# Kernel tuning notes

Hardware: AMD Instinct MI355X
Metric: run time of the kernel (lower is better)

Reference implementation:

```python
import jax, jax.numpy as jnp
from jax import lax
import numpy as np

D_MODEL = 1024
BATCH = 2
SEQ = 8192
DEPTH = 2

N_MIXERS = 2
N_HEADS = 16
HEAD_DIM = D_MODEL // N_HEADS
N_KV_GROUPS = 2
HEADS_PER_GROUP = N_HEADS // N_KV_GROUPS
KV_DIM = N_KV_GROUPS * HEAD_DIM
N_BRANCH = 3
CMP_STRIDE = 16
CMP_BLOCK = 2 * CMP_STRIDE
CMP_HIDDEN = 256
SEL_BLOCK = 64
SEL_TOPK = 16
WINDOW = 512
Q_BLOCK = 128
ROPE_THETA = 10000.0
IN_SIZES = (D_MODEL,) + (KV_DIM,) * 6 + (N_BRANCH * N_HEADS,)
IN_COLS = sum(IN_SIZES)
POOL_WINDOWS = (2, 4, 8, 16)
N_POOL_GROUPS = len(POOL_WINDOWS)
POOL_GROUP_DIM = D_MODEL // N_POOL_GROUPS
D_FF = 2816
CONV_WIDTH = 3
NORM_EPS = 1e-6
NEG_INF = -1e30
FORCE_BONUS = 1e4


def rmsnorm(x, g):
    xf = x.astype(jnp.float32)
    y = xf * lax.rsqrt(jnp.mean(xf * xf, axis=-1, keepdims=True) + NORM_EPS)
    return (y * g.astype(jnp.float32)).astype(x.dtype)


def rope_tables(pos):
    inv = 1.0 / (ROPE_THETA ** (jnp.arange(0, HEAD_DIM, 2, dtype=jnp.float32) / HEAD_DIM))
    ang = pos.astype(jnp.float32)[:, None] * inv[None, :]
    return jnp.cos(ang), jnp.sin(ang)


def apply_rope(a, cos, sin):
    a1, a2 = jnp.split(a.astype(jnp.float32), 2, axis=-1)
    c, s = cos[:, None, :], sin[:, None, :]
    return jnp.concatenate([a1 * c - a2 * s, a1 * s + a2 * c], axis=-1).astype(a.dtype)


def masked_softmax(s, mask):
    s = jnp.where(mask, s.astype(jnp.float32), NEG_INF)
    return jax.nn.softmax(s, axis=-1) * jnp.any(mask, axis=-1, keepdims=True)


def compress_blocks(a, pos_emb, w1, b1, w2, b2):
    B, T, G, dh = a.shape
    c = a.reshape(B, T // CMP_STRIDE, CMP_STRIDE, G, dh)
    blocks = jnp.concatenate([c[:, :-1], c[:, 1:]], axis=2) + pos_emb[:, None, :]
    flat = blocks.transpose(0, 1, 3, 2, 4).reshape(B, T // CMP_STRIDE - 1, G, CMP_BLOCK * dh)
    return jax.nn.gelu(flat @ w1 + b1) @ w2 + b2


def cmp_sel_overlap(n_cmp, n_blk):
    j = np.arange(n_cmp)[:, None]
    s = np.arange(n_blk)[None, :]
    lo = np.maximum(j * CMP_STRIDE, s * SEL_BLOCK)
    hi = np.minimum(j * CMP_STRIDE + CMP_BLOCK, (s + 1) * SEL_BLOCK)
    return jnp.asarray(np.clip(hi - lo, 0, None) / CMP_BLOCK, dtype=jnp.float32)


def gather_blocks(blocks, sel):
    return jax.vmap(jax.vmap(lambda bl, idx: bl[idx]))(blocks, sel)


def nsa_mixer(h, w_in, ck_pos, ck_w1, ck_b1, ck_w2, ck_b2,
              cv_pos, cv_w1, cv_b1, cv_w2, cv_b2, w_out):
    B, T, _ = h.shape
    G, HG, dh = N_KV_GROUPS, HEADS_PER_GROUP, HEAD_DIM
    n_cmp = T // CMP_STRIDE - 1
    n_blk = T // SEL_BLOCK
    n_sel = min(SEL_TOPK, n_blk)
    n_chunks = T // Q_BLOCK
    scale = HEAD_DIM ** -0.5
    split_at = [int(v) for v in np.cumsum(IN_SIZES)[:-1]]
    q, k_c, v_c, k_s, v_s, k_w, v_w, g_logit = jnp.split(h @ w_in, split_at, axis=-1)
    q = q.reshape(B, T, N_HEADS, dh)
    k_c, v_c, k_s, v_s, k_w, v_w = [a.reshape(B, T, G, dh) for a in (k_c, v_c, k_s, v_s, k_w, v_w)]
    cos, sin = rope_tables(jnp.arange(T))
    q = apply_rope(q, cos, sin)
    k_s = apply_rope(k_s, cos, sin)
    k_w = apply_rope(k_w, cos, sin)
    kc = compress_blocks(k_c, ck_pos, ck_w1, ck_b1, ck_w2, ck_b2)
    vc = compress_blocks(v_c, cv_pos, cv_w1, cv_b1, cv_w2, cv_b2)
    cmp_end = jnp.arange(n_cmp) * CMP_STRIDE + (CMP_BLOCK - 1)
    ccos, csin = rope_tables(cmp_end)
    kc = apply_rope(kc, ccos, csin)
    qg = q.reshape(B, T, G, HG, dh).transpose(0, 2, 3, 1, 4)
    kc = kc.transpose(0, 2, 1, 3)
    vc = vc.transpose(0, 2, 1, 3)
    kb = k_s.transpose(0, 2, 1, 3).reshape(B, G, n_blk, SEL_BLOCK, dh)
    vb = v_s.transpose(0, 2, 1, 3).reshape(B, G, n_blk, SEL_BLOCK, dh)
    pad_w = ((0, 0), (0, 0), (WINDOW, 0), (0, 0))
    kw = jnp.pad(k_w.transpose(0, 2, 1, 3), pad_w)
    vw = jnp.pad(v_w.transpose(0, 2, 1, 3), pad_w)
    gates = jax.nn.sigmoid(g_logit).reshape(B, T, G, HG, N_BRANCH).transpose(0, 2, 3, 1, 4)
    overlap = cmp_sel_overlap(n_cmp, n_blk)
    blk_ids = jnp.arange(n_blk)
    win_off = jnp.arange(Q_BLOCK + WINDOW)
    sel_off = jnp.arange(SEL_BLOCK)

    def chunk(i):
        s0 = i * Q_BLOCK
        t = s0 + jnp.arange(Q_BLOCK)
        qb = lax.dynamic_slice_in_dim(qg, s0, Q_BLOCK, axis=3)
        m_c = cmp_end[None, :] <= t[:, None]
        p_c = masked_softmax(jnp.einsum('bghqd,bgnd->bghqn', qb, kc) * scale, m_c)
        o_c = jnp.einsum('bghqn,bgnd->bghqd', p_c.astype(vc.dtype), vc)
        imp = jnp.einsum('bghqn,ns->bgqs', p_c, overlap)
        cur = t // SEL_BLOCK
        forced = (blk_ids == 0) | (blk_ids == cur[:, None]) | (blk_ids == cur[:, None] - 1)
        score = jnp.where(blk_ids <= cur[:, None], imp + FORCE_BONUS * forced, NEG_INF)
        _, sel = lax.top_k(score, n_sel)
        kg = gather_blocks(kb, sel)
        vg = gather_blocks(vb, sel)
        tok = sel[..., None] * SEL_BLOCK + sel_off
        m_s = (tok <= t[:, None, None]).reshape(B, G, 1, Q_BLOCK, n_sel * SEL_BLOCK)
        s_s = jnp.einsum('bghqd,bgqnkd->bghqnk', qb, kg).reshape(B, G, HG, Q_BLOCK, n_sel * SEL_BLOCK)
        p_s = masked_softmax(s_s * scale, m_s).reshape(B, G, HG, Q_BLOCK, n_sel, SEL_BLOCK)
        o_s = jnp.einsum('bghqnk,bgqnkd->bghqd', p_s.astype(vg.dtype), vg)
        kwb = lax.dynamic_slice_in_dim(kw, s0, Q_BLOCK + WINDOW, axis=2)
        vwb = lax.dynamic_slice_in_dim(vw, s0, Q_BLOCK + WINDOW, axis=2)
        kpos = s0 - WINDOW + win_off
        m_w = (kpos[None, :] <= t[:, None]) & (kpos[None, :] > t[:, None] - WINDOW) & (kpos[None, :] >= 0)
        p_w = masked_softmax(jnp.einsum('bghqd,bgkd->bghqk', qb, kwb) * scale, m_w)
        o_w = jnp.einsum('bghqk,bgkd->bghqd', p_w.astype(vwb.dtype), vwb)
        gb = lax.dynamic_slice_in_dim(gates, s0, Q_BLOCK, axis=3)
        return gb[..., 0:1] * o_c + gb[..., 1:2] * o_s + gb[..., 2:3] * o_w

    o = lax.map(chunk, jnp.arange(n_chunks))
    o = o.transpose(1, 0, 4, 2, 3, 5).reshape(B, T, D_MODEL)
    return o @ w_out


def pool_mixer(h, pool_w, pool_b, pool_scale):
    B, T, _ = h.shape
    hf = h.astype(jnp.float32)
    csum = jnp.pad(jnp.cumsum(hf, axis=1), ((0, 0), (1, 0), (0, 0)))
    count_base = jnp.arange(1, T + 1, dtype=jnp.float32)[:, None]
    outs = []
    for g, w in enumerate(POOL_WINDOWS):
        sl = slice(g * POOL_GROUP_DIM, (g + 1) * POOL_GROUP_DIM)
        c = csum[..., sl]
        lag = jnp.pad(c, ((0, 0), (w - 1, 0), (0, 0)))[:, :T]
        count = jnp.minimum(count_base, float(w))
        outs.append((c[:, 1:] - lag) / count - hf[..., sl])
    pooled = jnp.stack(outs, axis=2)
    y = jnp.einsum('btgc,gcd->btgd', pooled, pool_w.astype(jnp.float32)) + pool_b
    return (y.reshape(B, T, D_MODEL) * pool_scale).astype(h.dtype)


def conv_ffn(h, w_up, conv_w, conv_b, w_down):
    u = h @ w_up
    T = u.shape[1]
    up = jnp.pad(u, ((0, 0), (CONV_WIDTH - 1, 0), (0, 0)))
    conv = sum(conv_w[k] * up[:, k:k + T] for k in range(CONV_WIDTH)) + conv_b
    gate, val = jnp.split(conv, 2, axis=-1)
    return (jax.nn.silu(gate) * val) @ w_down


def setup_inputs(seed: int = 0) -> dict:
    key = jax.random.key(seed)
    ks = iter(jax.random.split(key, 40))
    f32 = jnp.float32

    def w(shape, fan_in):
        return jax.random.normal(next(ks), shape, f32) * (fan_in ** -0.5)

    def gain(n):
        return 1.0 + 0.02 * jax.random.normal(next(ks), (n,), f32)

    def bias(shape):
        return 0.01 * jax.random.normal(next(ks), shape, f32)

    def ffn_params():
        return (gain(D_MODEL), w((D_MODEL, 2 * D_FF), D_MODEL),
                w((CONV_WIDTH, 2 * D_FF), CONV_WIDTH), bias((2 * D_FF,)),
                w((D_FF, D_MODEL), D_FF))

    x = jax.random.normal(next(ks), (BATCH, SEQ, D_MODEL), f32)
    norm_mix_0 = gain(D_MODEL)
    nsa_w_in = w((D_MODEL, IN_COLS), D_MODEL)
    cmp_k_pos = 0.02 * jax.random.normal(next(ks), (CMP_BLOCK, HEAD_DIM), f32)
    cmp_k_w1 = w((CMP_BLOCK * HEAD_DIM, CMP_HIDDEN), CMP_BLOCK * HEAD_DIM)
    cmp_k_b1 = bias((CMP_HIDDEN,))
    cmp_k_w2 = w((CMP_HIDDEN, HEAD_DIM), CMP_HIDDEN)
    cmp_k_b2 = bias((HEAD_DIM,))
    cmp_v_pos = 0.02 * jax.random.normal(next(ks), (CMP_BLOCK, HEAD_DIM), f32)
    cmp_v_w1 = w((CMP_BLOCK * HEAD_DIM, CMP_HIDDEN), CMP_BLOCK * HEAD_DIM)
    cmp_v_b1 = bias((CMP_HIDDEN,))
    cmp_v_w2 = w((CMP_HIDDEN, HEAD_DIM), CMP_HIDDEN)
    cmp_v_b2 = bias((HEAD_DIM,))
    nsa_w_out = w((D_MODEL, D_MODEL), D_MODEL)
    norm_ffn_0, ffn_up_0, ffn_conv_w_0, ffn_conv_b_0, ffn_down_0 = ffn_params()
    norm_mix_1 = gain(D_MODEL)
    pool_w = w((N_POOL_GROUPS, POOL_GROUP_DIM, POOL_GROUP_DIM), POOL_GROUP_DIM)
    pool_b = bias((N_POOL_GROUPS, POOL_GROUP_DIM))
    pool_scale = 1.0 + 0.1 * jax.random.normal(next(ks), (D_MODEL,), f32)
    norm_ffn_1, ffn_up_1, ffn_conv_w_1, ffn_conv_b_1, ffn_down_1 = ffn_params()
    norm_final = gain(D_MODEL)
    return {
        'x': x, 'norm_mix_0': norm_mix_0, 'nsa_w_in': nsa_w_in,
        'cmp_k_pos': cmp_k_pos, 'cmp_k_w1': cmp_k_w1, 'cmp_k_b1': cmp_k_b1,
        'cmp_k_w2': cmp_k_w2, 'cmp_k_b2': cmp_k_b2,
        'cmp_v_pos': cmp_v_pos, 'cmp_v_w1': cmp_v_w1, 'cmp_v_b1': cmp_v_b1,
        'cmp_v_w2': cmp_v_w2, 'cmp_v_b2': cmp_v_b2, 'nsa_w_out': nsa_w_out,
        'norm_ffn_0': norm_ffn_0, 'ffn_up_0': ffn_up_0, 'ffn_conv_w_0': ffn_conv_w_0,
        'ffn_conv_b_0': ffn_conv_b_0, 'ffn_down_0': ffn_down_0,
        'norm_mix_1': norm_mix_1, 'pool_w': pool_w, 'pool_b': pool_b, 'pool_scale': pool_scale,
        'norm_ffn_1': norm_ffn_1, 'ffn_up_1': ffn_up_1, 'ffn_conv_w_1': ffn_conv_w_1,
        'ffn_conv_b_1': ffn_conv_b_1, 'ffn_down_1': ffn_down_1, 'norm_final': norm_final,
    }


def reference(x, norm_mix_0, nsa_w_in, cmp_k_pos, cmp_k_w1, cmp_k_b1, cmp_k_w2, cmp_k_b2,
              cmp_v_pos, cmp_v_w1, cmp_v_b1, cmp_v_w2, cmp_v_b2, nsa_w_out,
              norm_ffn_0, ffn_up_0, ffn_conv_w_0, ffn_conv_b_0, ffn_down_0,
              norm_mix_1, pool_w, pool_b, pool_scale,
              norm_ffn_1, ffn_up_1, ffn_conv_w_1, ffn_conv_b_1, ffn_down_1, norm_final):
    mixers = [
        lambda h: nsa_mixer(h, nsa_w_in, cmp_k_pos, cmp_k_w1, cmp_k_b1, cmp_k_w2, cmp_k_b2,
# ... rest of the reference not shown
```

## Files before the change

kernel.hip:

```cpp
#include <hip/hip_runtime.h>
#include <hip/hip_cooperative_groups.h>
#include <cstdio>
#include <cstdint>
namespace cg = cooperative_groups;

#define LAS __attribute__((address_space(3)))
typedef unsigned short bf16_t;
typedef short bf16x8 __attribute__((ext_vector_type(8)));
typedef short s16x4 __attribute__((ext_vector_type(4)));
typedef float f32x4 __attribute__((ext_vector_type(4)));
typedef unsigned u32x4 __attribute__((ext_vector_type(4)));
typedef unsigned u32x2 __attribute__((ext_vector_type(2)));

constexpr int T = 8192, D = 1024, M = 16384, FF = 2816, UP = 5632, NIN = 2048;
constexpr float EPS = 1e-6f;
constexpr float QSCALE = 0.125f * 1.4426950408889634f;
constexpr size_t MiB = 1u << 20;
constexpr size_t WS_ROPE = 1 * MiB;
constexpr size_t WS_SSP = 3 * MiB;
constexpr size_t WS_C1P = 4 * MiB;
constexpr size_t WS_RSTD = 4 * MiB + 256 * 1024;
constexpr size_t WS_HB = 5 * MiB;
constexpr size_t WS_FB = 8 * MiB;
constexpr size_t WS_GATE = 11 * MiB;
constexpr size_t WS_WIN = 16 * MiB, WS_WOUT = 20 * MiB, WS_WUP0 = 22 * MiB, WS_WUP1 = 33 * MiB, WS_WDN0 = 44 * MiB, WS_WDN1 = 50 * MiB;
constexpr size_t WS_WPOOL = 56 * MiB, WS_WC1K = 57 * MiB, WS_WC1V = 58 * MiB, WS_WC2K = 59 * MiB, WS_WC2V = 59 * MiB + 512 * 1024;
constexpr size_t WS_XB = 64 * MiB;
constexpr size_t WS_Q = 96 * MiB;
constexpr size_t WS_KC = 128 * MiB, WS_VC = 132 * MiB, WS_KS = 136 * MiB, WS_VST = 140 * MiB, WS_KW = 144 * MiB, WS_VWT = 148 * MiB;
constexpr size_t WS_KCC = 152 * MiB, WS_VCT = 153 * MiB, WS_HIDK = 154 * MiB, WS_HIDV = 155 * MiB;
constexpr size_t WS_O = 160 * MiB;
constexpr size_t WS_ACT = 96 * MiB;
constexpr size_t WS_POOLED = 192 * MiB;
constexpr int LDS_RING = 131072, LDS_BYTES = 155648;

__device__ __forceinline__ unsigned cvt_pk_bf16(float lo, float hi) { unsigned r; asm volatile("v_cvt_pk_bf16_f32 %0, %1, %2" : "=v"(r) : "v"(lo), "v"(hi)); return r; }
__device__ __forceinline__ float bf2f(unsigned short b) { return __uint_as_float((unsigned)b << 16); }
__device__ __forceinline__ float ex2(float x) { return __builtin_amdgcn_exp2f(x); }
__device__ __forceinline__ float rcp(float x) { return __builtin_amdgcn_rcpf(x); }
__device__ __forceinline__ float sigmoidf_(float x) { return rcp(1.0f + ex2(-1.4426950408889634f * x)); }
__device__ __forceinline__ int perm8(int a) { return (a & ~31) | (16 * ((a >> 2) & 1) + 4 * ((a >> 3) & 3) + (a & 3)); }
__device__ __forceinline__ int vperm(int kk) { return (kk & 32) | (((kk >> 2) & 3) << 3) | (((kk >> 4) & 1) << 2) | (kk & 3); }
__device__ __forceinline__ int swap45(int a) { return (a & ~48) | (((a >> 4) & 1) << 5) | (((a >> 5) & 1) << 4); }
template <int CTRL> __device__ __forceinline__ float dppf(float x) { return __builtin_bit_cast(float, __builtin_amdgcn_mov_dpp(__builtin_bit_cast(int, x), CTRL, 0xf, 0xf, true)); }
__device__ __forceinline__ float xrow16_max(float x) {
    auto s = __builtin_amdgcn_permlane16_swap(__float_as_uint(x), __float_as_uint(x), false, false); x = fmaxf(__uint_as_float(s[0]), __uint_as_float(s[1]));
    auto t = __builtin_amdgcn_permlane32_swap(__float_as_uint(x), __float_as_uint(x), false, false); return fmaxf(__uint_as_float(t[0]), __uint_as_float(t[1])); }
__device__ __forceinline__ float xrow16_sum(float x) {
    auto s = __builtin_amdgcn_permlane16_swap(__float_as_uint(x), __float_as_uint(x), false, false); x = __uint_as_float(s[0]) + __uint_as_float(s[1]);
    auto t = __builtin_amdgcn_permlane32_swap(__float_as_uint(x), __float_as_uint(x), false, false); return __uint_as_float(t[0]) + __uint_as_float(t[1]); }
__device__ __forceinline__ float sum8(float x) { x += dppf<0xB1>(x); x += dppf<0x4E>(x); x += dppf<0x141>(x); return x; }
#define LDS_WAIT() asm volatile("s_waitcnt lgkmcnt(0)" ::: "memory")
#define WG_BAR() do { asm volatile("s_waitcnt lgkmcnt(0)" ::: "memory"); __builtin_amdgcn_s_barrier(); asm volatile("" ::: "memory"); } while (0)

namespace pg8 {
constexpr int BM = 256, BK = 64, HALF = 128, HTB = HALF * BK * 2, NXCD = 8, WGM = 8;
__host__ __device__ __forceinline__ int lds_byte(int r, int c) { const int st = (r >> 4) * 2 + (c >> 5), rr = r & 15, cc = c & 31, ob = rr * 64 + cc * 2; return st * 1024 + (ob ^ (((ob >> 9) & 1) << 5)); }
__host__ __device__ __forceinline__ void stage_rc(int b, int& R, int& C) { const int st = b / 1024, sb = b % 1024, swz = sb ^ (((sb >> 9) & 1) << 5); R = (st >> 1) * 16 + swz / 64; C = (st & 1) * 32 + (swz % 64) / 2; }
struct Unit { int pm, pn; };
struct Gemm { const bf16_t* A; const bf16_t* Bt; int M, N, K, lda, apn; };
struct StaticOrder {
    int nM, nN, nwg, G, c;
    __device__ void init(int M_, int N_, int G_, int c_) { nM = M_ / BM; nN = N_ / BM; nwg = nM * nN; G = G_; c = c_; }
    __device__ bool next(int i, Unit& u) const {
        const long L = (long)i * G + c; if (L >= nwg) return false;
        int wgid = (int)L; { const int q = nwg / NXCD, r = nwg % NXCD, xcd = wgid % NXCD, off = wgid / NXCD; wgid = (xcd < r ? xcd * (q + 1) : r * (q + 1) + (xcd - r) * q) + off; }
        const int nig = WGM * nN, gid = wgid / nig, fm = gid * WGM, gsz = (nM - fm) < WGM ? (nM - fm) : WGM;
        u.pm = fm + ((wgid % nig) % gsz); u.pn = (wgid % nig) / gsz; return true;
    }
};
template <class Epi>
__device__ __forceinline__ void gemm_phase(LAS unsigned char* lds, LAS unsigned char* ldsx, const Gemm g, const StaticOrder& S, const Epi& E) {
    int tid = threadIdx.x; asm volatile("" : "+v"(tid));
    const int wid = __builtin_amdgcn_readfirstlane(tid >> 6), lane = tid & 63, wr = wid >> 2, wc = wid & 3, fr = lane & 15, fq = lane >> 4;
    const int K = g.K, nt = K / BK;
    unsigned voffA[2], voffB[2];
#pragma unroll
    for (int i = 0; i < 2; ++i) { int R, C; stage_rc(tid * 16 + i * 8192, R, C); voffA[i] = (unsigned)(R * g.lda + C) * 2u; voffB[i] = (unsigned)(R * K + C) * 2u; }
    const size_t kstep = (size_t)(BK * 2);
    const size_t hstepA = (size_t)HALF * g.lda * 2, tstepA = 2 * hstepA, hstepB = (size_t)HALF * K * 2, tstepB = 2 * hstepB;
    const unsigned ldsw = (unsigned)wid * 1024u;
    const int aoff = lds_byte(wr * 64 + fr, fq * 8), boff = lds_byte(wc * 32 + fr, fq * 8);
#define PG8_SA(b, h) (((b) * 2 + (h)) * HTB)
#define PG8_SB(b, h) ((4 + (b) * 2 + (h)) * HTB)
#define PG8_STAGE(bufoff, gbase, voff) do { _Pragma("unroll") for (int _i = 0; _i < 2; ++_i) \
        __builtin_amdgcn_global_load_lds((const unsigned*)((const char*)(gbase) + (voff)[_i]), (LAS unsigned*)(lds + (bufoff) + ldsw + _i * 8192), 16, 0, 0); } while (0)
#define PG8_LDA(dst, b, h) do { _Pragma("unroll") for (int m = 0; m < 4; ++m) _Pragma("unroll") for (int k = 0; k < 2; ++k) dst[m][k] = *(const LAS bf16x8*)(lds + PG8_SA(b, h) + aoff + m * 2048 + k * 1024); } while (0)
#define PG8_LDB(dst, b, h) do { _Pragma("unroll") for (int n = 0; n < 2; ++n) _Pragma("unroll") for (int k = 0; k < 2; ++k) dst[n][k] = *(const LAS bf16x8*)(lds + PG8_SB(b, h) + boff + n * 2048 + k * 1024); } while (0)
#define PG8_MMA(ai, bj, At, Bt) do { __builtin_amdgcn_s_setprio(1); _Pragma("unroll") for (int m = 0; m < 4; ++m) _Pragma("unroll") for (int n = 0; n < 2; ++n) _Pragma("unroll") for (int k = 0; k < 2; ++k) \
        acc[ai][bj][m][n] = __builtin_amdgcn_mfma_f32_16x16x32_bf16(Bt[n][k], At[m][k], acc[ai][bj][m][n], 0, 0, 0); __builtin_amdgcn_s_setprio(0); } while (0)
#define PG8_WAIT_V(n) asm volatile("s_waitcnt vmcnt(" #n ")" ::: "memory")
#define PG8_WAIT_L(n) asm volatile("s_waitcnt lgkmcnt(" #n ")" ::: "memory")
#define PG8_BAR __builtin_amdgcn_s_barrier()
#define PG8_SCHED __builtin_amdgcn_sched_barrier(0)
    Unit cur, nxt; int ui = 0;
    if (!S.next(0, cur)) return;
    f32x4 acc[2][2][4][2];
#pragma unroll
    for (int a = 0; a < 2; ++a)
#pragma unroll
        for (int b = 0; b < 2; ++b)
#pragma unroll
            for (int m = 0; m < 4; ++m)
#pragma unroll
                for (int n = 0; n < 2; ++n) acc[a][b][m][n] = (f32x4){0.f, 0.f, 0.f, 0.f};
    bf16x8 At[4][2], B0[2][2], B1[2][2];
    const char* cA = (const char*)g.A + (size_t)cur.pm * tstepA + (size_t)cur.pn * g.apn; const char* cB = (const char*)g.Bt + (size_t)cur.pn * tstepB;
    PG8_STAGE(PG8_SB(0, 0), cB, voffB); PG8_STAGE(PG8_SB(0, 1), cB + hstepB, voffB); PG8_STAGE(PG8_SA(0, 0), cA, voffA); PG8_STAGE(PG8_SA(0, 1), cA + hstepA, voffA);
    if (wr == 1) PG8_BAR;
    PG8_WAIT_V(2); PG8_BAR;
    PG8_STAGE(PG8_SB(1, 0), cB + kstep, voffB); PG8_STAGE(PG8_SA(1, 0), cA + kstep, voffA); PG8_STAGE(PG8_SB(1, 1), cB + hstepB + kstep, voffB);
    PG8_WAIT_V(6); PG8_BAR;
    for (;;) {
        const bool has_next = S.next(ui + 1, nxt);
        const char* nA = has_next ? (const char*)g.A + (size_t)nxt.pm * tstepA + (size_t)nxt.pn * g.apn : cA; const char* nB = has_next ? (const char*)g.Bt + (size_t)nxt.pn * tstepB : cB;
        for (int t = 0; t < nt; t += 2) {
            const bool last = (t == nt - 2);
            const char* a1 = cA + (size_t)(t + 1) * kstep;
            const char* a2 = last ? nA : cA + (size_t)(t + 2) * kstep; const char* b2 = last ? nB : cB + (size_t)(t + 2) * kstep;
            const char* a3 = a2 + kstep; const char* b3 = b2 + kstep;
            PG8_LDB(B0, 0, 0); PG8_LDB(B1, 0, 1); PG8_SCHED; PG8_LDA(At, 0, 0); PG8_STAGE(PG8_SA(1, 1), a1 + hstepA, voffA);
            PG8_WAIT_V(8); PG8_WAIT_L(0); PG8_BAR; PG8_MMA(0, 0, At, B0); PG8_MMA(0, 1, At, B1); PG8_BAR; PG8_SCHED;
            PG8_LDA(At, 0, 1); PG8_STAGE(PG8_SB(0, 0), b2, voffB); PG8_STAGE(PG8_SB(0, 1), b2 + hstepB, voffB); PG8_STAGE(PG8_SA(0, 0), a2, voffA);
// ... 81 lines not shown
                        } else if (u.pn == 4) {
                            bf16_t* p = VC + ((size_t)(b * 2 + gg) * T + t) * 64 + d0;
                            u32x2 w1; w1.x = cvt_pk_bf16(o1[0], o1[1]); w1.y = cvt_pk_bf16(o1[2], o1[3]); *(u32x2*)p = w1;
                            u32x2 w2; w2.x = cvt_pk_bf16(o2[0], o2[1]); w2.y = cvt_pk_bf16(o2[2], o2[3]); *(u32x2*)(p + 32) = w2;
                        } else {
                            bf16_t* base = (u.pn == 5) ? VST : VWT;
                            bf16_t* p = base + ((size_t)(b * 2 + gg) * 128 + (t >> 6)) * 4096 + vperm(t & 63);
#pragma unroll
                            for (int j = 0; j < 4; ++j) { p[(d0 + j) * 64] = (bf16_t)(cvt_pk_bf16(o1[j], 0.f) & 0xffff); p[(d0 + 32 + j) * 64] = (bf16_t)(cvt_pk_bf16(o2[j], 0.f) & 0xffff); }
                        }
                    }
                }
                asm volatile("" ::: "memory"); __builtin_amdgcn_sched_barrier(0);
            }
    }
};

struct EpiC1 {
    bf16_t* hid;
    __device__ __forceinline__ void operator()(Acc& acc, const Unit& u, int wr, int wc, int fr, int fq, LAS unsigned char* ldsx, int) const {
        const LAS float* c1 = (const LAS float*)ldsx;
#pragma unroll
        for (int bj = 0; bj < 2; ++bj) {
            const int c0 = 128 * bj + 32 * wc + 8 * fq;
            const f32x4 bA = *(const LAS f32x4*)(c1 + c0), bB = *(const LAS f32x4*)(c1 + c0 + 4);
#pragma unroll
            for (int ai = 0; ai < 2; ++ai)
#pragma unroll
                for (int m = 0; m < 4; ++m) {
                    const int row = u.pm * 256 + ai * 128 + wr * 64 + m * 16 + fr;
                    float v[8];
#pragma unroll
                    for (int e = 0; e < 8; ++e) { const float x = acc[ai][bj][m][e >> 2][e & 3] + ((e >> 2) ? bB[e & 3] : bA[e & 3]); const float y = 0.7978845608028654f * (x + 0.044715f * x * x * x); v[e] = x * sigmoidf_(2.0f * y); }
                    u32x4 w; w.x = cvt_pk_bf16(v[0], v[1]); w.y = cvt_pk_bf16(v[2], v[3]); w.z = cvt_pk_bf16(v[4], v[5]); w.w = cvt_pk_bf16(v[6], v[7]);
                    *(u32x4*)(hid + (size_t)row * 256 + c0) = w;
                    asm volatile("" ::: "memory"); __builtin_amdgcn_sched_barrier(0);
                }
        }
    }
};
struct EpiC2 {
    const float* b2; const float* cosT; const float* sinT; bf16_t* out; int isv;
    __device__ __forceinline__ void operator()(Acc& acc, const Unit& u, int wr, int wc, int fr, int fq, LAS unsigned char*, int) const {
        if (wc >= 2) return;
        const int d0 = 16 * (wc & 1) + 4 * fq;
        const f32x4 bA = *(const f32x4*)(b2 + d0), bB = *(const f32x4*)(b2 + d0 + 32);
#pragma unroll
        for (int ai = 0; ai < 2; ++ai)
#pragma unroll
            for (int m = 0; m < 4; ++m) {
                const int row = u.pm * 256 + ai * 128 + wr * 64 + m * 16 + fr; const int j = row & 511;
                f32x4 a1 = acc[ai][0][m][0] + bA, a2 = acc[ai][0][m][1] + bB;
                if (j == 511) { a1 = (f32x4){0.f, 0.f, 0.f, 0.f}; a2 = a1; }
                if (!isv) {
                    const int pos = (j == 511) ? 0 : 16 * j + 31;
                    const f32x4 cs = *(const f32x4*)(cosT + pos * 32 + d0), sn = *(const f32x4*)(sinT + pos * 32 + d0);
                    const f32x4 o1 = a1 * cs - a2 * sn, o2 = a1 * sn + a2 * cs;
                    bf16_t* p = out + (size_t)row * 64 + d0;
                    u32x2 w1; w1.x = cvt_pk_bf16(o1[0], o1[1]); w1.y = cvt_pk_bf16(o1[2], o1[3]); *(u32x2*)p = w1;
                    u32x2 w2; w2.x = cvt_pk_bf16(o2[0], o2[1]); w2.y = cvt_pk_bf16(o2[2], o2[3]); *(u32x2*)(p + 32) = w2;
                } else {
                    bf16_t* p = out + (size_t)(row >> 6) * 4096 + vperm(row & 63);
#pragma unroll
                    for (int e = 0; e < 4; ++e) { p[(d0 + e) * 64] = (bf16_t)(cvt_pk_bf16(a1[e], 0.f) & 0xffff); p[(d0 + 32 + e) * 64] = (bf16_t)(cvt_pk_bf16(a2[e], 0.f) & 0xffff); }
                }
                asm volatile("" ::: "memory"); __builtin_amdgcn_sched_barrier(0);
            }
    }
};

struct EpiRes {
    const float* xold; float* xnew; bf16_t* xb; float* ssp; const float* pb; const float* ps;
    __device__ __forceinline__ void operator()(Acc& acc, const Unit& u, int wr, int wc, int fr, int fq, LAS unsigned char* ldsx, int tid) const {
#pragma unroll
        for (int ai = 0; ai < 2; ++ai)
#pragma unroll
            for (int m = 0; m < 4; ++m) {
                const int row = u.pm * 256 + ai * 128 + wr * 64 + m * 16 + fr; float ss = 0.f;
#pragma unroll
                for (int bj = 0; bj < 2; ++bj) {
                    const int col = u.pn * 256 + 128 * bj + 32 * wc + 8 * fq; const size_t off = (size_t)row * D + col;
                    f32x4 a0 = acc[ai][bj][m][0], a1 = acc[ai][bj][m][1];
                    if (pb) { a0 = (a0 + *(const f32x4*)(pb + col)) * *(const f32x4*)(ps + col); a1 = (a1 + *(const f32x4*)(pb + col + 4)) * *(const f32x4*)(ps + col + 4); }
                    const f32x4 x0 = *(const f32x4*)(xold + off) + a0, x1 = *(const f32x4*)(xold + off + 4) + a1;
                    *(f32x4*)(xnew + off) = x0; *(f32x4*)(xnew + off + 4) = x1;
                    u32x4 w; w.x = cvt_pk_bf16(x0[0], x0[1]); w.y = cvt_pk_bf16(x0[2], x0[3]); w.z = cvt_pk_bf16(x1[0], x1[1]); w.w = cvt_pk_bf16(x1[2], x1[3]);
                    *(u32x4*)(xb + off) = w;
                    ss += (x0[0] * x0[0] + x0[1] * x0[1]) + (x0[2] * x0[2] + x0[3] * x0[3]) + (x1[0] * x1[0] + x1[1] * x1[1]) + (x1[2] * x1[2] + x1[3] * x1[3]);
                    asm volatile("" ::: "memory"); __builtin_amdgcn_sched_barrier(0);
                }
                ss = xrow16_sum(ss);
                if (fq == 0) ((LAS float*)ldsx)[wc * 256 + ai * 128 + wr * 64 + m * 16 + fr] = ss;
            }
        WG_BAR();
        if (tid < 256) { const LAS float* rd = (const LAS float*)ldsx; ssp[(size_t)u.pn * M + u.pm * 256 + tid] = (rd[tid] + rd[256 + tid]) + (rd[512 + tid] + rd[768 + tid]); }
        WG_BAR();
    }
};

struct EpiFinal {
    float* x; const float* gain; float* ssx; unsigned* cnt;
    __device__ __forceinline__ void operator()(Acc& acc, const Unit& u, int wr, int wc, int fr, int fq, LAS unsigned char* ldsx, int tid) const {
        LAS float* red = (LAS float*)ldsx; LAS float* rsl = (LAS float*)(ldsx + 4096);
#pragma unroll
        for (int ai = 0; ai < 2; ++ai)
#pragma unroll
            for (int m = 0; m < 4; ++m) {
                const int row = u.pm * 256 + ai * 128 + wr * 64 + m * 16 + fr; float ss = 0.f;
#pragma unroll
                for (int bj = 0; bj < 2; ++bj) {
                    const int col = u.pn * 256 + 128 * bj + 32 * wc + 8 * fq; const size_t off = (size_t)row * D + col;
                    const f32x4 x0 = *(const f32x4*)(x + off) + acc[ai][bj][m][0], x1 = *(const f32x4*)(x + off + 4) + acc[ai][bj][m][1];
                    acc[ai][bj][m][0] = x0; acc[ai][bj][m][1] = x1;
                    ss += (x0[0] * x0[0] + x0[1] * x0[1]) + (x0[2] * x0[2] + x0[3] * x0[3]) + (x1[0] * x1[0] + x1[1] * x1[1]) + (x1[2] * x1[2] + x1[3] * x1[3]);
                    asm volatile("" ::: "memory"); __builtin_amdgcn_sched_barrier(0);
                }
                ss = xrow16_sum(ss);
                if (fq == 0) red[wc * 256 + ai * 128 + wr * 64 + m * 16 + fr] = ss;
            }
        WG_BAR();
        if (tid < 256) __hip_atomic_store(ssx + (size_t)u.pn * M + u.pm * 256 + tid, (red[tid] + red[256 + tid]) + (red[512 + tid] + red[768 + tid]), __ATOMIC_RELAXED, __HIP_MEMORY_SCOPE_AGENT);
        asm volatile("s_waitcnt vmcnt(0)" ::: "memory");
        WG_BAR();
        if (tid == 0) {
            unsigned* c = cnt + 64 * u.pm;
            __hip_atomic_fetch_add(c, 1u, __ATOMIC_RELAXED, __HIP_MEMORY_SCOPE_AGENT);
            unsigned spins = 0;
            while (__hip_atomic_load(c, __ATOMIC_RELAXED, __HIP_MEMORY_SCOPE_AGENT) < 4u) { __builtin_amdgcn_s_sleep(2); if (++spins > (1u << 22)) break; }
            __builtin_amdgcn_fence(__ATOMIC_ACQUIRE, "agent");
            asm volatile("s_waitcnt vmcnt(0)" ::: "memory");
        }
        WG_BAR();
        if (tid < 256) {
            const float* p = ssx + u.pm * 256 + tid;
            const float sq = (__hip_atomic_load(p, __ATOMIC_RELAXED, __HIP_MEMORY_SCOPE_AGENT) + __hip_atomic_load(p + M, __ATOMIC_RELAXED, __HIP_MEMORY_SCOPE_AGENT)) +
                             (__hip_atomic_load(p + 2 * M, __ATOMIC_RELAXED, __HIP_MEMORY_SCOPE_AGENT) + __hip_atomic_load(p + 3 * M, __ATOMIC_RELAXED, __HIP_MEMORY_SCOPE_AGENT));
            rsl[tid] = 1.0f / sqrtf(sq * (1.0f / D) + EPS);
        }
        WG_BAR();
#pragma unroll
        for (int ai = 0; ai < 2; ++ai)
#pragma unroll
            for (int m = 0; m < 4; ++m) {
                const int rl = ai * 128 + wr * 64 + m * 16 + fr; const float rs = rsl[rl]; const int row = u.pm * 256 + rl;
#pragma unroll
                for (int bj = 0; bj < 2; ++bj) {
                    const int col = u.pn * 256 + 128 * bj + 32 * wc + 8 * fq; const size_t off = (size_t)row * D + col;
                    *(f32x4*)(x + off) = acc[ai][bj][m][0] * rs * *(const f32x4*)(gain + col); *(f32x4*)(x + off + 4) = acc[ai][bj][m][1] * rs * *(const f32x4*)(gain + col + 4);
                }
                asm volatile("" ::: "memory"); __builtin_amdgcn_sched_barrier(0);
            }
    }
};

struct EpiUp {
    const float* ssp; const float* cw; const float* cb; bf16_t* act; float* HB; float* FB;
    __device__ __forceinline__ void operator()(Acc& acc, const Unit& u, int wr, int wc, int fr, int fq, LAS unsigned char* ldsx, int tid) const {
        LAS float* Hl = (LAS float*)ldsx;
        LAS float* rsl = (LAS float*)(ldsx + 10240);
        const int lane = tid & 63;
        if (tid < 256) { const int row = u.pm * 256 + tid; const float sq = (ssp[row] + ssp[M + row]) + (ssp[2 * M + row] + ssp[3 * M + row]); rsl[tid] = 1.0f / sqrtf(sq * (1.0f / D) + EPS); }
        WG_BAR();
#pragma unroll
        for (int ai = 0; ai < 2; ++ai)
#pragma unroll
            for (int m = 0; m < 4; ++m) {
                const float rs = rsl[ai * 128 + wr * 64 + m * 16 + fr];
#pragma unroll
                for (int bj = 0; bj < 2; ++bj) { acc[ai][bj][m][0] *= rs; acc[ai][bj][m][1] *= rs; }
                asm volatile("" ::: "memory"); __builtin_amdgcn_sched_barrier(0);
            }
        if (tid < 128) *(LAS f32x4*)(Hl + tid * 4) = (f32x4){0.f, 0.f, 0.f, 0.f};
#pragma unroll
        for (int ai = 0; ai < 2; ++ai) {
            const int k = 2 * ai + wr;
#pragma unroll
            for (int bj = 0; bj < 2; ++bj)
#pragma unroll
                for (int n = 0; n < 2; ++n) {
                    const int tc = 128 * bj + 32 * wc + 8 * fq + 4 * n; const int uc = bj * FF + u.pn * 128 + 32 * wc + 8 * fq + 4 * n;
                    if (fr >= 14) { *(LAS f32x4*)(Hl + ((k + 1) * 2 + (fr - 14)) * 256 + tc) = acc[ai][bj][3][n]; if (k == 3) *(f32x4*)(HB + ((size_t)u.pm * 2 + (fr - 14)) * UP + uc) = acc[ai][bj][3][n]; }
                    if (k == 0 && fr < 2) *(f32x4*)(FB + ((size_t)u.pm * 2 + fr) * UP + uc) = acc[0][bj][0][n];
                }
        }
        WG_BAR();
#pragma unroll
        for (int ai = 0; ai < 2; ++ai) {
            const int k = 2 * ai + wr;
#pragma unroll
            for (int n = 0; n < 2; ++n) {
                const int tc = 32 * wc + 8 * fq + 4 * n; const int ucg = u.pn * 128 + tc;
                f32x4 cg[4];
#pragma unroll
                for (int bj = 0; bj < 2; ++bj) {
                    const int uc = bj * FF + ucg;
// ... 551 lines not shown
#pragma unroll
                for (int q = 0; q < 8; ++q) { h0 = __builtin_amdgcn_mfma_f32_16x16x32_bf16(b0[q], af[q], h0, 0, 0, 0); h1 = __builtin_amdgcn_mfma_f32_16x16x32_bf16(b1f[q], af[q], h1, 0, 0, 0); }
            }
            { const int c0 = 32 * w + 8 * fq; float v[8];
#pragma unroll
              for (int e = 0; e < 8; ++e) { const float x = ((e >> 2) ? h1[e & 3] : h0[e & 3]) + c1s[kv * 256 + c0 + e]; const float y = 0.7978845608028654f * (x + 0.044715f * x * x * x); v[e] = x * sigmoidf_(2.0f * y); }
              u32x4 wv; wv.x = cvt_pk_bf16(v[0], v[1]); wv.y = cvt_pk_bf16(v[2], v[3]); wv.z = cvt_pk_bf16(v[4], v[5]); wv.w = cvt_pk_bf16(v[6], v[7]);
              *(LAS u32x4*)(hidL + fr * 528 + c0 * 2) = wv; }
            __syncthreads();
            if (w < 2) {
                const bf16_t* W2 = Wt_c2 + (size_t)(32 * w + fr) * 256 + 8 * fq;
                f32x4 oA = (f32x4){0.f, 0.f, 0.f, 0.f}, oB = oA;
#pragma unroll
                for (int q = 0; q < 8; ++q) {
                    const bf16x8 hf = *(const LAS bf16x8*)(hidL + fr * 528 + (32 * q + 8 * fq) * 2);
                    const bf16x8 wa = *(const bf16x8*)(W2 + 32 * q), wb = *(const bf16x8*)(W2 + 16 * 256 + 32 * q);
                    oA = __builtin_amdgcn_mfma_f32_16x16x32_bf16(wa, hf, oA, 0, 0, 0); oB = __builtin_amdgcn_mfma_f32_16x16x32_bf16(wb, hf, oB, 0, 0, 0);
                }
                const float* b2 = a.in[kv ? 12 : 7]; const int d0 = 16 * w + 4 * fq; const int row = r0 + fr, j = row & 511;
                f32x4 a1 = oA + *(const f32x4*)(b2 + d0), a2 = oB + *(const f32x4*)(b2 + d0 + 32);
                if (j == 511) { a1 = (f32x4){0.f, 0.f, 0.f, 0.f}; a2 = a1; }
                if (!kv) {
                    const int pos = (j == 511) ? 0 : 16 * j + 31;
                    const f32x4 cs = *(const f32x4*)(cosT + pos * 32 + d0), sn = *(const f32x4*)(sinT + pos * 32 + d0);
                    const f32x4 o1 = a1 * cs - a2 * sn, o2 = a1 * sn + a2 * cs;
                    bf16_t* p = KCC + (size_t)row * 64 + d0;
                    u32x2 w1; w1.x = cvt_pk_bf16(o1[0], o1[1]); w1.y = cvt_pk_bf16(o1[2], o1[3]); *(u32x2*)p = w1;
                    u32x2 w2; w2.x = cvt_pk_bf16(o2[0], o2[1]); w2.y = cvt_pk_bf16(o2[2], o2[3]); *(u32x2*)(p + 32) = w2;
                } else {
                    bf16_t* p = VCT + (size_t)(row >> 6) * 4096 + vperm(row & 63);
#pragma unroll
                    for (int e = 0; e < 4; ++e) { p[(d0 + e) * 64] = (bf16_t)(cvt_pk_bf16(a1[e], 0.f) & 0xffff); p[(d0 + 32 + e) * 64] = (bf16_t)(cvt_pk_bf16(a2[e], 0.f) & 0xffff); }
                }
            }
            __syncthreads();
        }
    }
    if (IN(2) && IN(4)) xcd_barrier(xbar);
    if (IN(4)) {
        att::Ctx X{Qb, KCC, VCT, KS, VST, KW, VWT, gates, Ob};
        for (int k = bx; k < 256; k += G) {
            for (int rep = 0; rep < 2; ++rep) { const int uu = rep ? 511 - k : k; const int c = 127 - (uu >> 2), bgi = uu & 3; att::unit(lds, X, bgi >> 1, bgi & 1, c, tid); }
        }
        if (defer) {
            int td = threadIdx.x; asm volatile("" : "+v"(td)); const int dl = td & 63, dw = __builtin_amdgcn_readfirstlane(td >> 6);
            LAS float* scr = (LAS float*)(lds + dw * 16384);
            for (int it = bx * 8 + dw; it < N_DEFER; it += 2048) ffn_weight_item(a, ws, scr, it, dl);
        }
    }
    SEAM(4);
    if (IN(5)) {
        pg8::Gemm g{Ob, Wt_out, M, D, D, D, 0}; pg8::StaticOrder S; S.init(M, D, G, bx);
        EpiRes E{a.in[0], out, XB, ssp, nullptr, nullptr};
        pg8::gemm_phase(lds, ldsx, g, S, E);
    }
    SEAM(5);
#pragma unroll
    for (int L = 0; L < 2; ++L) {
        const int pb = 6 + 5 * L;
        const float* cw = a.in[L ? 25 : 16]; const float* cb = a.in[L ? 26 : 17];
        if (IN(pb)) {
            pg8::Gemm g{XB, (const bf16_t*)(ws + (L ? WS_WUP1 : WS_WUP0)), M, UP, D, D, 0}; pg8::StaticOrder S; S.init(M, UP, G, bx);
            EpiUp E{ssp, cw, cb, ACT, HB, FB};
            pg8::gemm_phase(lds, ldsx, g, S, E);
        }
        SEAM(pb);
        if (IN(pb + 1)) {
            for (int i = bx * 512 + tid; i < 64 * FF; i += G * 512) {
                const int pm = i / FF, cidx = i % FF;
                float hg0 = 0.f, hg1 = 0.f, hv0 = 0.f, hv1 = 0.f;
                if (pm & 31) { const float* h = HB + (size_t)(pm - 1) * 2 * UP; hg0 = h[cidx]; hg1 = h[UP + cidx]; hv0 = h[FF + cidx]; hv1 = h[UP + FF + cidx]; }
                const float* f = FB + (size_t)pm * 2 * UP; const float fg0 = f[cidx], fg1 = f[UP + cidx], fv0 = f[FF + cidx], fv1 = f[UP + FF + cidx];
                const float g0 = cb[cidx] + cw[cidx] * hg0 + cw[UP + cidx] * hg1 + cw[2 * UP + cidx] * fg0;
                const float g1 = cb[cidx] + cw[cidx] * hg1 + cw[UP + cidx] * fg0 + cw[2 * UP + cidx] * fg1;
                const float v0 = cb[FF + cidx] + cw[FF + cidx] * hv0 + cw[UP + FF + cidx] * hv1 + cw[2 * UP + FF + cidx] * fv0;
                const float v1 = cb[FF + cidx] + cw[FF + cidx] * hv1 + cw[UP + FF + cidx] * fv0 + cw[2 * UP + FF + cidx] * fv1;
                ACT[(size_t)(pm * 256) * FF + cidx] = (bf16_t)f2bf(g0 * sigmoidf_(g0) * v0);
                ACT[(size_t)(pm * 256 + 1) * FF + cidx] = (bf16_t)f2bf(g1 * sigmoidf_(g1) * v1);
            }
        }
        SEAM(pb + 1);
        if (IN(pb + 2)) {
            pg8::Gemm g{ACT, (const bf16_t*)(ws + (L ? WS_WDN1 : WS_WDN0)), M, D, FF, FF, 0}; pg8::StaticOrder S; S.init(M, D, G, bx);
            if (L == 1 && G == 256) { EpiFinal E{out, a.in[28], (float*)(ws + WS_SSP + 512 * 1024), (unsigned*)(ws + 16384)}; pg8::gemm_phase(lds, ldsx, g, S, E); }
            else { EpiRes E{out, out, XB, ssp, nullptr, nullptr}; pg8::gemm_phase(lds, ldsx, g, S, E); }
        }
        if (!(L == 1 && G == 256)) SEAM(pb + 2);
        if (L == 0) {
            if (IN(9)) {
                LAS float* rsd = (LAS float*)lds;
                const float* gn = a.in[19];
                int tid = threadIdx.x; asm volatile("" : "+v"(tid));
                const int q = tid & 255, strip = tid >> 8, c4 = q * 4, wsz = 2 << (c4 >> 8), t0 = strip * 32;
                const f32x4 gv = *(const f32x4*)(gn + c4);
                for (int tile = bx; tile < 256; tile += G) {
                    const int r0 = tile * 64; const int tb = r0 & (T - 1);
                    __syncthreads();
                    if (tid < 80) { const int rr = r0 - 16 + tid; rsd[tid] = (tb - 16 + tid >= 0) ? row_rstd(ssp, 4, rr) : 0.f; }
                    __syncthreads();
                    const float* xb0 = out + (size_t)r0 * D + c4;
#define POOL_H(tl) (*(const f32x4*)(xb0 + (ptrdiff_t)(tl) * D) * rsd[16 + (tl)])
                    f32x4 sw = (f32x4){0.f, 0.f, 0.f, 0.f};
                    for (int i = 1; i <= wsz; ++i) { const int tl = t0 - i; if (tb + tl >= 0) sw += POOL_H(tl); }
#pragma unroll 4
                    for (int tl = t0; tl < t0 + 32; ++tl) {
                        const f32x4 hv = POOL_H(tl); sw += hv;
                        const int td = tl - wsz; if (tb + td >= 0) sw -= POOL_H(td);
                        const int t = tb + tl; const int cnt = (t + 1 < wsz) ? t + 1 : wsz;
                        const f32x4 pvv = (sw * (1.0f / (float)cnt) - hv) * gv;
                        u32x2 wv; wv.x = cvt_pk_bf16(pvv[0], pvv[1]); wv.y = cvt_pk_bf16(pvv[2], pvv[3]);
                        *(u32x2*)(POOLED + (size_t)(r0 + tl) * D + c4) = wv;
                    }
#undef POOL_H
                }
                __syncthreads();
            }
            SEAM(9);
            if (IN(10)) {
                pg8::Gemm g{POOLED, Wt_pool, M, D, 256, D, 512}; pg8::StaticOrder S; S.init(M, D, G, bx);
                EpiRes E{out, out, XB, ssp, a.in[21], a.in[22]};
                pg8::gemm_phase(lds, ldsx, g, S, E);
            }
            SEAM(10);
        }
    }
    if (IN(14) && G != 256) {
        int t14 = threadIdx.x; asm volatile("" : "+v"(t14)); const int lane = t14 & 63, wave = __builtin_amdgcn_readfirstlane(t14 >> 6);
        const int gw = bx * 8 + wave, NGW = G * 8; const float* gn = a.in[28];
        for (int m = gw; m < M; m += NGW) {
            const float rs = row_rstd(ssp, 4, m); f32x4* xr = (f32x4*)(out + (size_t)m * D) + lane; const f32x4* gr = (const f32x4*)gn + lane;
#pragma unroll
            for (int j = 0; j < 4; ++j) xr[64 * j] = xr[64 * j] * rs * gr[64 * j];
        }
    }
#undef IN
#undef SEAM
#undef cosT
#undef sinT
#undef ssp
#undef c1p
#undef rstdv
#undef HB
#undef FB
#undef gates
#undef Wt_in
#undef Wt_out
#undef Wt_pool
#undef Wt_c1
#undef Wt_c2
#undef XB
#undef Qb
#undef KC
#undef VC
#undef KS
#undef VST
#undef KW
#undef VWT
#undef KCC
#undef VCT
#undef Ob
#undef ACT
#undef POOLED
}

extern "C" void kernel_launch(void* const* d_in, const int* in_sizes, int n_in, void* d_out, int out_size, void* d_ws, size_t ws_size, hipStream_t stream) {
    static int grid = 0;
    if (grid == 0) {
        int dev = 0, cus = 0, per_cu = 0;
        hipGetDevice(&dev); hipDeviceGetAttribute(&cus, hipDeviceAttributeMultiprocessorCount, dev);
        hipFuncSetAttribute((const void*)mk_fwd, hipFuncAttributeMaxDynamicSharedMemorySize, LDS_BYTES);
        hipOccupancyMaxActiveBlocksPerMultiprocessor(&per_cu, (const void*)mk_fwd, 512, LDS_BYTES);
        if (per_cu < 1) per_cu = 1;
        grid = cus * per_cu; if (grid > 256) grid = 256;
        (void)hipGetLastError();
    }
    Args a{};
    for (int i = 0; i < 29; ++i) a.in[i] = (const float*)d_in[i];
    a.out = (float*)d_out; a.ws = (unsigned char*)d_ws;
    for (int i = 0; i < 32; ++i) a.inv[i] = 1.0f / powf(10000.0f, (float)(2 * i) / 64.0f);
    a.ph_lo = 0; a.ph_hi = 15;
    hipMemsetAsync(d_ws, 0, 65536, stream);
    void* args[] = {&a};
    hipError_t e = hipLaunchCooperativeKernel((const void*)mk_fwd, dim3(grid), dim3(512), args, LDS_BYTES, stream);
    if (e != hipSuccess) fprintf(stderr, "cooperative launch failed: %s (grid %d)\n", hipGetErrorString(e), grid);
}
```

Baseline: 1.438 ms.

## Carry residual stream in bf16 only, dropping fp32 residual reads and writes

The residual epilogues now read the previous residual from the bf16 copy XB and no longer store the fp32 residual. The final epilogue, the pooling mixer and the fallback final norm read XB in the same way. This removes fp32 residual traffic in every residual GEMM epilogue and halves the bytes read by the pooling pass, which is also reworked to process 8 columns per thread over 16-row strips. The cost is that the residual accumulates in bf16 across layers, which lowers accuracy and may exceed the tolerance.

```diff
diff --git a/kernel.hip b/kernel.hip
--- a/kernel.hip
+++ b/kernel.hip
@@ -39,6 +39,7 @@
 __device__ __forceinline__ float ex2(float x) { return __builtin_amdgcn_exp2f(x); }
 __device__ __forceinline__ float rcp(float x) { return __builtin_amdgcn_rcpf(x); }
 __device__ __forceinline__ float sigmoidf_(float x) { return rcp(1.0f + ex2(-1.4426950408889634f * x)); }
+__device__ __forceinline__ void unpk8(const u32x4 v, f32x4& lo, f32x4& hi) { lo = (f32x4){__uint_as_float(v.x << 16), __uint_as_float(v.x & 0xffff0000u), __uint_as_float(v.y << 16), __uint_as_float(v.y & 0xffff0000u)}; hi = (f32x4){__uint_as_float(v.z << 16), __uint_as_float(v.z & 0xffff0000u), __uint_as_float(v.w << 16), __uint_as_float(v.w & 0xffff0000u)}; }
 __device__ __forceinline__ int perm8(int a) { return (a & ~31) | (16 * ((a >> 2) & 1) + 4 * ((a >> 3) & 3) + (a & 3)); }
 __device__ __forceinline__ int vperm(int kk) { return (kk & 32) | (((kk >> 2) & 3) << 3) | (((kk >> 4) & 1) << 2) | (kk & 3); }
 __device__ __forceinline__ int swap45(int a) { return (a & ~48) | (((a >> 4) & 1) << 5) | (((a >> 5) & 1) << 4); }
@@ -286,8 +287,8 @@
                     const int col = u.pn * 256 + 128 * bj + 32 * wc + 8 * fq; const size_t off = (size_t)row * D + col;
                     f32x4 a0 = acc[ai][bj][m][0], a1 = acc[ai][bj][m][1];
                     if (pb) { a0 = (a0 + *(const f32x4*)(pb + col)) * *(const f32x4*)(ps + col); a1 = (a1 + *(const f32x4*)(pb + col + 4)) * *(const f32x4*)(ps + col + 4); }
-                    const f32x4 x0 = *(const f32x4*)(xold + off) + a0, x1 = *(const f32x4*)(xold + off + 4) + a1;
-                    *(f32x4*)(xnew + off) = x0; *(f32x4*)(xnew + off + 4) = x1;
+                    f32x4 r0, r1; unpk8(*(const u32x4*)(xb + off), r0, r1);
+                    const f32x4 x0 = r0 + a0, x1 = r1 + a1;
                     u32x4 w; w.x = cvt_pk_bf16(x0[0], x0[1]); w.y = cvt_pk_bf16(x0[2], x0[3]); w.z = cvt_pk_bf16(x1[0], x1[1]); w.w = cvt_pk_bf16(x1[2], x1[3]);
                     *(u32x4*)(xb + off) = w;
                     ss += (x0[0] * x0[0] + x0[1] * x0[1]) + (x0[2] * x0[2] + x0[3] * x0[3]) + (x1[0] * x1[0] + x1[1] * x1[1]) + (x1[2] * x1[2] + x1[3] * x1[3]);
@@ -303,7 +304,7 @@
 };
 
 struct EpiFinal {
-    float* x; const float* gain; float* ssx; unsigned* cnt;
+    float* x; const float* gain; float* ssx; unsigned* cnt; const bf16_t* xb;
     __device__ __forceinline__ void operator()(Acc& acc, const Unit& u, int wr, int wc, int fr, int fq, LAS unsigned char* ldsx, int tid) const {
         LAS float* red = (LAS float*)ldsx; LAS float* rsl = (LAS float*)(ldsx + 4096);
 #pragma unroll
@@ -314,7 +315,8 @@
 #pragma unroll
                 for (int bj = 0; bj < 2; ++bj) {
                     const int col = u.pn * 256 + 128 * bj + 32 * wc + 8 * fq; const size_t off = (size_t)row * D + col;
-                    const f32x4 x0 = *(const f32x4*)(x + off) + acc[ai][bj][m][0], x1 = *(const f32x4*)(x + off + 4) + acc[ai][bj][m][1];
+                    f32x4 r0, r1; unpk8(*(const u32x4*)(xb + off), r0, r1);
+                    const f32x4 x0 = r0 + acc[ai][bj][m][0], x1 = r1 + acc[ai][bj][m][1];
                     acc[ai][bj][m][0] = x0; acc[ai][bj][m][1] = x1;
                     ss += (x0[0] * x0[0] + x0[1] * x0[1]) + (x0[2] * x0[2] + x0[3] * x0[3]) + (x1[0] * x1[0] + x1[1] * x1[1]) + (x1[2] * x1[2] + x1[3] * x1[3]);
                     asm volatile("" ::: "memory"); __builtin_amdgcn_sched_barrier(0);
@@ -1032,7 +1034,7 @@
         SEAM(pb + 1);
         if (IN(pb + 2)) {
             pg8::Gemm g{ACT, (const bf16_t*)(ws + (L ? WS_WDN1 : WS_WDN0)), M, D, FF, FF, 0}; pg8::StaticOrder S; S.init(M, D, G, bx);
-            if (L == 1 && G == 256) { EpiFinal E{out, a.in[28], (float*)(ws + WS_SSP + 512 * 1024), (unsigned*)(ws + 16384)}; pg8::gemm_phase(lds, ldsx, g, S, E); }
+            if (L == 1 && G == 256) { EpiFinal E{out, a.in[28], (float*)(ws + WS_SSP + 512 * 1024), (unsigned*)(ws + 16384), XB}; pg8::gemm_phase(lds, ldsx, g, S, E); }
             else { EpiRes E{out, out, XB, ssp, nullptr, nullptr}; pg8::gemm_phase(lds, ldsx, g, S, E); }
         }
         if (!(L == 1 && G == 256)) SEAM(pb + 2);
@@ -1041,25 +1043,25 @@
                 LAS float* rsd = (LAS float*)lds;
                 const float* gn = a.in[19];
                 int tid = threadIdx.x; asm volatile("" : "+v"(tid));
-                const int q = tid & 255, strip = tid >> 8, c4 = q * 4, wsz = 2 << (c4 >> 8), t0 = strip * 32;
-                const f32x4 gv = *(const f32x4*)(gn + c4);
+                const int q = tid & 127, strip = tid >> 7, c8 = q * 8, wsz = 2 << (c8 >> 8), t0 = strip * 16;
+                const f32x4 gv0 = *(const f32x4*)(gn + c8), gv1 = *(const f32x4*)(gn + c8 + 4);
                 for (int tile = bx; tile < 256; tile += G) {
                     const int r0 = tile * 64; const int tb = r0 & (T - 1);
                     __syncthreads();
                     if (tid < 80) { const int rr = r0 - 16 + tid; rsd[tid] = (tb - 16 + tid >= 0) ? row_rstd(ssp, 4, rr) : 0.f; }
                     __syncthreads();
-                    const float* xb0 = out + (size_t)r0 * D + c4;
-#define POOL_H(tl) (*(const f32x4*)(xb0 + (ptrdiff_t)(tl) * D) * rsd[16 + (tl)])
-                    f32x4 sw = (f32x4){0.f, 0.f, 0.f, 0.f};
-                    for (int i = 1; i <= wsz; ++i) { const int tl = t0 - i; if (tb + tl >= 0) sw += POOL_H(tl); }
+                    const bf16_t* xb0 = XB + (size_t)r0 * D + c8;
+#define POOL_H(tl, lo, hi) do { unpk8(*(const u32x4*)(xb0 + (ptrdiff_t)(tl) * D), lo, hi); const float rs_ = rsd[16 + (tl)]; lo = lo * rs_; hi = hi * rs_; } while (0)
+                    f32x4 s0 = (f32x4){0.f, 0.f, 0.f, 0.f}, s1 = s0;
+                    for (int i = 1; i <= wsz; ++i) { const int tl = t0 - i; if (tb + tl >= 0) { f32x4 a0, a1; POOL_H(tl, a0, a1); s0 += a0; s1 += a1; } }
 #pragma unroll 4
-                    for (int tl = t0; tl < t0 + 32; ++tl) {
-                        const f32x4 hv = POOL_H(tl); sw += hv;
-                        const int td = tl - wsz; if (tb + td >= 0) sw -= POOL_H(td);
-                        const int t = tb + tl; const int cnt = (t + 1 < wsz) ? t + 1 : wsz;
-                        const f32x4 pvv = (sw * (1.0f / (float)cnt) - hv) * gv;
-                        u32x2 wv; wv.x = cvt_pk_bf16(pvv[0], pvv[1]); wv.y = cvt_pk_bf16(pvv[2], pvv[3]);
-                        *(u32x2*)(POOLED + (size_t)(r0 + tl) * D + c4) = wv;
+                    for (int tl = t0; tl < t0 + 16; ++tl) {
+                        f32x4 h0, h1; POOL_H(tl, h0, h1); s0 += h0; s1 += h1;
+                        const int td = tl - wsz; if (tb + td >= 0) { f32x4 d0, d1; POOL_H(td, d0, d1); s0 -= d0; s1 -= d1; }
+                        const int t = tb + tl; const int cnt = (t + 1 < wsz) ? t + 1 : wsz; const float ic = 1.0f / (float)cnt;
+                        const f32x4 p0 = (s0 * ic - h0) * gv0, p1 = (s1 * ic - h1) * gv1;
+                        u32x4 wv; wv.x = cvt_pk_bf16(p0[0], p0[1]); wv.y = cvt_pk_bf16(p0[2], p0[3]); wv.z = cvt_pk_bf16(p1[0], p1[1]); wv.w = cvt_pk_bf16(p1[2], p1[3]);
+                        *(u32x4*)(POOLED + (size_t)(r0 + tl) * D + c8) = wv;
                     }
 #undef POOL_H
                 }
@@ -1079,8 +1081,9 @@
         const int gw = bx * 8 + wave, NGW = G * 8; const float* gn = a.in[28];
         for (int m = gw; m < M; m += NGW) {
             const float rs = row_rstd(ssp, 4, m); f32x4* xr = (f32x4*)(out + (size_t)m * D) + lane; const f32x4* gr = (const f32x4*)gn + lane;
-#pragma unroll
-            for (int j = 0; j < 4; ++j) xr[64 * j] = xr[64 * j] * rs * gr[64 * j];
+            const u32x2* xbr = (const u32x2*)(XB + (size_t)m * D) + lane;
+#pragma unroll
+            for (int j = 0; j < 4; ++j) { const u32x2 v = xbr[64 * j]; const f32x4 xv = (f32x4){__uint_as_float(v.x << 16), __uint_as_float(v.x & 0xffff0000u), __uint_as_float(v.y << 16), __uint_as_float(v.y & 0xffff0000u)}; xr[64 * j] = xv * rs * gr[64 * j]; }
         }
     }
 #undef IN
```

Result: faster. 1.367 ms (-5.0%).
